# Kernel tuning notes

Measured on AMD Instinct MI355X. Metric: run time of the kernel, lower is better.

Reference implementation:

```python
import jax
import jax.numpy as jnp
from jax import lax
import numpy as np

D_MODEL = 1024
BATCH = 2
SEQ = 16384
DEPTH = 4

GRID_W = 64
CTX_LEN = 256
HEAD_DIM = 64
SCALE = HEAD_DIM ** -0.5
ROPE_HALF = HEAD_DIM // 2
ROPE_FREQS = HEAD_DIM // 4
ROPE_THETA = 10000.0
Q_BLOCK = 128
A_HEADS = 8
A_KV_HEADS = 2
B_HEADS = 8
B_KV_HEADS = 2
WINDOW = 128
C_HEADS = 8
NA_ROWS = 8
NA_COLS = 16
D_HEADS = 8
DECAY_LORA = 64
ICLR_LORA = 64
GATE_LORA = 128
GN_EPS = 64e-5
RMS_EPS = 1e-6
NEG_INF = -1e30
FFN_HIDDEN = -(-8 * D_MODEL // (3 * 256)) * 256

A_Q = A_HEADS * HEAD_DIM
A_KV = A_KV_HEADS * HEAD_DIM
B_Q = B_HEADS * HEAD_DIM
B_KV = B_KV_HEADS * HEAD_DIM
C_W = C_HEADS * HEAD_DIM
D_W = D_HEADS * HEAD_DIM
EVEN_WIDTHS = (A_Q, A_KV, A_KV, B_Q, B_KV, B_KV)
EVEN_IN = A_Q + 2 * A_KV + B_Q + 2 * B_KV
EVEN_MIX = A_Q + B_Q
D_SHIFT_W = 3 * D_W + DECAY_LORA + ICLR_LORA + GATE_LORA
ODD_IN = 3 * C_W + D_SHIFT_W
ODD_MIX = C_W + D_W
N_EVEN = (DEPTH + 1) // 2
N_ODD = DEPTH // 2


def _split(t, widths):
    return jnp.split(t, [int(o) for o in np.cumsum(widths)[:-1]], axis=-1)


def rms_norm(t, gain):
    tf = t.astype(jnp.float32)
    tf = tf * lax.rsqrt(jnp.mean(tf * tf, axis=-1, keepdims=True) + RMS_EPS)
    return (tf * gain.astype(jnp.float32)).astype(t.dtype)


def modulate(t, shift, scale):
    return t * (1 + scale) + shift


def heads(t, n):
    return t.reshape(t.shape[:-1] + (n, HEAD_DIM))


def group(q, n_kv):
    return q.reshape(q.shape[:2] + (n_kv, q.shape[2] // n_kv, HEAD_DIM))


def axial_rope_tables(n_tokens):
    t = jnp.arange(n_tokens, dtype=jnp.int32)
    row = (t // GRID_W).astype(jnp.float32)
    col = (t % GRID_W).astype(jnp.float32)
    inv = ROPE_THETA ** (-jnp.arange(ROPE_FREQS, dtype=jnp.float32) / ROPE_FREQS)
    ang = jnp.concatenate([row[:, None] * inv, col[:, None] * inv], axis=-1)
    return jnp.cos(ang), jnp.sin(ang)


def apply_rope(t, cos, sin):
    c = cos[None, :, None, :].astype(t.dtype)
    s = sin[None, :, None, :].astype(t.dtype)
    t1, t2 = t[..., :ROPE_HALF], t[..., ROPE_HALF:]
    return jnp.concatenate([t1 * c - t2 * s, t1 * s + t2 * c], axis=-1)


def _sink_column(sink, shape):
    col = sink.astype(jnp.float32).reshape(1, shape[1], shape[2], 1, 1)
    return jnp.broadcast_to(col, shape[:-1] + (1,))


def dense_attention(q, k, v, sink=None):
    B, L, HKV, G, _ = q.shape
    n = k.shape[1]
    s = jnp.einsum('bqkgd,bnkd->bkgqn', q, k, preferred_element_type=jnp.float32) * SCALE
    if sink is not None:
        s = jnp.concatenate([s, _sink_column(sink, s.shape)], axis=-1)
    p = jax.nn.softmax(s, axis=-1)[..., :n].astype(v.dtype)
    return jnp.einsum('bkgqn,bnkd->bqkgd', p, v).reshape(B, L, HKV * G * HEAD_DIM)


def global_attention(q, k, v, kc, vc):
    B, S, HKV, G, _ = q.shape
    nblk = S // Q_BLOCK
    keys = jnp.concatenate([k, kc], axis=1)
    vals = jnp.concatenate([v, vc], axis=1)
    qb = jnp.moveaxis(q.reshape(B, nblk, Q_BLOCK, HKV, G, HEAD_DIM), 1, 0)

    def block(qblk):
        s = jnp.einsum('bqkgd,bnkd->bkgqn', qblk, keys, preferred_element_type=jnp.float32) * SCALE
        p = jax.nn.softmax(s, axis=-1).astype(vals.dtype)
        return jnp.einsum('bkgqn,bnkd->bqkgd', p, vals)

    o = lax.map(block, qb)
    return jnp.moveaxis(o, 0, 1).reshape(B, S, HKV * G * HEAD_DIM)


def window_attention(q, k, v, kc, vc, sink):
    B, S, HKV, G, _ = q.shape
    nblk = S // Q_BLOCK
    span = Q_BLOCK + 2 * WINDOW
    n_ctx = kc.shape[1]
    pad = ((0, 0), (WINDOW, WINDOW), (0, 0), (0, 0))
    kp, vp = jnp.pad(k, pad), jnp.pad(v, pad)
    qb = jnp.moveaxis(q.reshape(B, nblk, Q_BLOCK, HKV, G, HEAD_DIM), 1, 0)
    qi = jnp.arange(Q_BLOCK)[:, None]
    kj = jnp.arange(span)[None, :]
    band = jnp.abs(kj - WINDOW - qi) <= WINDOW

    def block(args):
        qblk, start = args
        ks = lax.dynamic_slice_in_dim(kp, start, span, axis=1)
        vs = lax.dynamic_slice_in_dim(vp, start, span, axis=1)
        pos = start - WINDOW + kj
        valid = band & (pos >= 0) & (pos < S)
        s_loc = jnp.einsum('bqkgd,bnkd->bkgqn', qblk, ks, preferred_element_type=jnp.float32) * SCALE
        s_loc = jnp.where(valid, s_loc, NEG_INF)
        s_ctx = jnp.einsum('bqkgd,bnkd->bkgqn', qblk, kc, preferred_element_type=jnp.float32) * SCALE
        s = jnp.concatenate([s_loc, s_ctx, _sink_column(sink, s_loc.shape)], axis=-1)
        p = jax.nn.softmax(s, axis=-1).astype(v.dtype)
        return (jnp.einsum('bkgqn,bnkd->bqkgd', p[..., :span], vs)
                + jnp.einsum('bkgqn,bnkd->bqkgd', p[..., span:span + n_ctx], vc))

    o = lax.map(block, (qb, jnp.arange(nblk) * Q_BLOCK))
    return jnp.moveaxis(o, 0, 1).reshape(B, S, HKV * G * HEAD_DIM)


def neighborhood_attention(q, k, v, kc, vc, rpb):
    B, S, H, _ = q.shape
    rows = S // GRID_W
    kr = min(NA_ROWS, rows)
    n_loc = kr * NA_COLS
    qg = jnp.moveaxis(q.reshape(B, rows, GRID_W, H, HEAD_DIM), 1, 0)
    kg = k.reshape(B, rows, GRID_W, H, HEAD_DIM)
    vg = v.reshape(B, rows, GRID_W, H, HEAD_DIM)
    col = jnp.arange(GRID_W)
    col_idx = jnp.clip(col - NA_COLS // 2, 0, GRID_W - NA_COLS)[:, None] + jnp.arange(NA_COLS)[None, :]
    dcol = col_idx - col[:, None] + NA_COLS - 1
    row_start = jnp.clip(jnp.arange(rows) - kr // 2, 0, rows - kr)

    def block(args):
        q_row, r, rs = args
        ks = lax.dynamic_slice_in_dim(kg, rs, kr, axis=1)[:, :, col_idx]
        vs = lax.dynamic_slice_in_dim(vg, rs, kr, axis=1)[:, :, col_idx]
        drow = rs + jnp.arange(kr) - r + NA_ROWS - 1
        bias = rpb[:, drow[None, :, None], dcol[:, None, :]].astype(jnp.float32)
        s_loc = jnp.einsum('bchd,bicjhd->bhcij', q_row, ks, preferred_element_type=jnp.float32) * SCALE + bias
        s_ctx = jnp.einsum('bchd,bnhd->bhcn', q_row, kc, preferred_element_type=jnp.float32) * SCALE
        s = jnp.concatenate([s_loc.reshape(B, H, GRID_W, n_loc), s_ctx], axis=-1)
        p = jax.nn.softmax(s, axis=-1).astype(v.dtype)
        p_loc = p[..., :n_loc].reshape(B, H, GRID_W, kr, NA_COLS)
        return (jnp.einsum('bhcij,bicjhd->bchd', p_loc, vs)
                + jnp.einsum('bhcn,bnhd->bchd', p[..., n_loc:], vc))

    o = lax.map(block, (qg, jnp.arange(rows), row_start))
    return jnp.moveaxis(o, 0, 1).reshape(B, S, H * HEAD_DIM)


def centred_shift_mix(z, mu):
    zp = jnp.pad(z, ((0, 0), (1, 1), (0, 0)))
    return z + (0.5 * (zp[:, :-2] + zp[:, 2:]) - z) * mu


def rwkv7_inputs(zd, w0, w2, a0, a2, g2, k_k, k_a):
    r, k, v, wd, ad, gd = _split(zd, (D_W, D_W, D_W, DECAY_LORA, ICLR_LORA, GATE_LORA))
    g = jax.nn.sigmoid(gd) @ g2
    kk = heads(k * k_k, D_HEADS).astype(jnp.float32)
    kk = kk / jnp.maximum(jnp.sqrt(jnp.sum(kk * kk, axis=-1, keepdims=True)), 1e-12)
    decay, kd, av = [], [], []
    for d in range(2):
        w = -jax.nn.softplus(-(w0[d] + jnp.tanh(wd) @ w2[d])) - 0.5
        a = jax.nn.sigmoid(a0[d] + ad @ a2[d])
        decay.append(heads(jnp.exp(-jnp.exp(w.astype(jnp.float32))), D_HEADS))
        kd.append(heads(k * (1 + (a - 1) * k_a), D_HEADS))
        av.append(heads(a, D_HEADS))
    return {"r": heads(r, D_HEADS), "v": heads(v, D_HEADS), "kk": kk, "g": g,
            "decay": decay, "k": kd, "a": av}


def wkv7_scan(state0, p, d, reverse, emit):
    seq = [p["decay"][d], p["k"][d], p["v"], p["kk"], p["a"][d]] + ([p["r"]] if emit else [])
    xs = tuple(jnp.moveaxis(t.astype(jnp.float32), 1, 0) for t in seq)

    def step(S, inp):
        w_t, k_t, v_t, kk_t, a_t = inp[:5]
        sa = jnp.einsum('bhvk,bhk->bhv', S, kk_t)
        S = (S * w_t[:, :, None, :] - sa[..., None] * (kk_t * a_t)[:, :, None, :]
             + v_t[..., None] * k_t[:, :, None, :])
        return S, (jnp.einsum('bhvk,bhk->bhv', S, inp[5]) if emit else None)

    S, ys = lax.scan(step, state0, xs, reverse=reverse)
    return S, (jnp.moveaxis(ys, 0, 1) if emit else None)


def rwkv7_readout(y, p, r_k, ln_w, ln_b):
    B, L, H, N = y.shape
    mean = jnp.mean(y, axis=-1, keepdims=True)
    var = jnp.mean(jnp.square(y - mean), axis=-1, keepdims=True)
    yn = ((y - mean) * lax.rsqrt(var + GN_EPS)).reshape(B, L, H * N)
    yn = yn * ln_w.astype(jnp.float32) + ln_b.astype(jnp.float32)
    r = p["r"].astype(jnp.float32)
    ksum = (p["k"][0] + p["k"][1]).astype(jnp.float32)
    bonus = jnp.sum(r * ksum * r_k.astype(jnp.float32), axis=-1, keepdims=True) * p["v"].astype(jnp.float32)
    return (yn + bonus.reshape(B, L, H * N)) * p["g"].astype(jnp.float32)


def even_mixer(h, hc, w_in, w_out, q_gain, k_gain, sink, cos, sin, need_ctx):
    qa, ka, va, qb, kb, vb = _split(h @ w_in, EVEN_WIDTHS)
    qca, kca, vca, qcb, kcb, vcb = _split(hc @ w_in, EVEN_WIDTHS)
    qa = apply_rope(rms_norm(heads(qa, A_HEADS), q_gain), cos, sin)
    ka = apply_rope(rms_norm(heads(ka, A_KV_HEADS), k_gain), cos, sin)
    kca = rms_norm(heads(kca, A_KV_HEADS), k_gain)
    va, vca = heads(va, A_KV_HEADS), heads(vca, A_KV_HEADS)
    qb = apply_rope(heads(qb, B_HEADS), cos, sin)
    kb = apply_rope(heads(kb, B_KV_HEADS), cos, sin)
    kcb, vb, vcb = heads(kcb, B_KV_HEADS), heads(vb, B_KV_HEADS), heads(vcb, B_KV_HEADS)
    y_a = global_attention(group(qa, A_KV_HEADS), ka, va, kca, vca)
    y_b = window_attention(group(qb, B_KV_HEADS), kb, vb, kcb, vcb, sink)
    y = jnp.concatenate([y_a, y_b], axis=-1) @ w_out
    if not need_ctx:
        return y, None
    qca = rms_norm(heads(qca, A_HEADS), q_gain)
    yc_a = dense_attention(group(qca, A_KV_HEADS), kca, vca)
    yc_b = dense_attention(group(heads(qcb, B_HEADS), B_KV_HEADS), kcb, vcb, sink)
    return y, jnp.concatenate([yc_a, yc_b], axis=-1) @ w_out


def odd_mixer(h, hc, w_in, w_out, rpb, mu, w0, w2, a0, a2, g2, k_k, k_a, r_k, ln_w, ln_b, need_ctx):
    q, k, v, zd = _split(h @ w_in, (C_W, C_W, C_W, D_SHIFT_W))
    qc, kc, vc, zdc = _split(hc @ w_in, (C_W, C_W, C_W, D_SHIFT_W))
# ... rest of the reference not shown
```

## Files before the change

### kernel.hip

```cpp
#include <hip/hip_runtime.h>
#include <hip/hip_cooperative_groups.h>
#include <cstdio>
#include <cstdint>
namespace cg = cooperative_groups;

#define DEV __device__ __forceinline__
typedef unsigned short u16;
typedef short bf16x8 __attribute__((ext_vector_type(8)));
typedef float f32x4 __attribute__((ext_vector_type(4)));
typedef const __attribute__((address_space(4))) float* cfp;
typedef const __attribute__((address_space(4))) unsigned* cup;

constexpr int DM = 1024, NB = 2, SEQ = 16384, NCTX = 256, RPB = SEQ + NCTX, MROWS = NB * RPB;
constexpr int FFH = 2816, ZDW = 1792;
constexpr float LOG2E = 1.4426950408889634f;
constexpr int NTHR = 512, NWAVE = 8;
constexpr int LDS_BYTES = 132096;

constexpr size_t MiB = 1u << 20;
constexpr size_t OFF_MOD = 0;
constexpr size_t OFF_ROPE = 512 * 1024;
constexpr size_t OFF_XC = 1 * MiB;
constexpr size_t OFF_WB = 3 * MiB;
constexpr size_t OFF_AO = 29 * MiB;
// ... 944 lines not shown
            for (int e = 0; e < 8; ++e) zs[e] = z[e] + (0.5f * (a[e] + c[e]) - z[e]) * mm[e];
            if (j == 0) *(uint4*)(R + (size_t)pp * 512 + ch) = pack8(zs);
            else if (j == 1) {
                const float4 k0 = *(const float4*)(kkw + ch - 512), k1 = *(const float4*)(kkw + ch - 512 + 4);
                const float kw[8] = {k0.x, k0.y, k0.z, k0.w, k1.x, k1.y, k1.z, k1.w};
                float t[8], ss = 0.f;
#pragma unroll
                for (int e = 0; e < 8; ++e) { t[e] = zs[e] * kw[e]; ss += t[e] * t[e]; }
                ss += __shfl_xor(ss, 1); ss += __shfl_xor(ss, 2); ss += __shfl_xor(ss, 4);
                const float inv = 1.f / fmaxf(sqrtf(ss), 1e-12f);
#pragma unroll
                for (int e = 0; e < 8; ++e) t[e] *= inv;
                *(uint4*)(KK + (size_t)pp * 512 + ch - 512) = pack8(t);
            } else if (j == 2) *(uint4*)(V + (size_t)pp * 512 + ch - 1024) = pack8(zs);
            else {
                float o[8];
#pragma unroll
                for (int e = 0; e < 8; ++e) o[e] = (lane < 8) ? tanhf(zs[e]) : (lane < 16) ? zs[e] : sigmoidf_(zs[e]);
                *(uint4*)(LA + (size_t)pp * 256 + ch - 1536) = pack8(o);
            }
        }
    }
}
struct EpiDecay { float* DEC; const float* w0; int d;
    DEV void operator()(int r, int c, float v, float) const {
        const float x = -(w0[c] + v); const float sp = x > 20.f ? x : log1pf(expf(x)); const float w = -sp - 0.5f;
        DEC[((size_t)r * 2 + d) * 512 + c] = expf(-expf(w)); } };
struct EpiIclr { u16* KD; u16* BQ; const u16* KK; const u16* ZDb; const float* a0; const float* ka; const float* muk; int d;
    DEV void operator()(int r, int c, float v, float) const {
        const float a = sigmoidf_(a0[c] + v);
        const float k = shiftmix_at(ZDb, r, 512 + c, muk[c]);
        KD[((size_t)r * 2 + d) * 512 + c] = (u16)f2bf(k * (1.f + (a - 1.f) * ka[c]));
        BQ[((size_t)r * 2 + d) * 512 + c] = (u16)f2bf(bf2f(KK[(size_t)r * 512 + c]) * a); } };
struct EpiGate { u16* G; DEV void operator()(int r, int c, float v, float) const { G[(size_t)r * 512 + c] = (u16)f2bf(v); } };

DEV int pos_to_pp(int s, int d) { return (s < NCTX) ? (d ? SEQ + NCTX - 1 - s : SEQ + s) : (d ? SEQ - 1 - (s - NCTX) : s - NCTX); }
struct StepV { float d; unsigned a; unsigned b; float v; };
DEV StepV load_step(const float* DEC, const u16* KD, const u16* BQ, const u16* KK, const u16* R, const u16* V, int pp, int h, int d, int lane) {
    const size_t e1 = (size_t)pp * 512 + h * 64, e2 = ((size_t)pp * 2 + d) * 512 + h * 64;
    StepV s;
    s.d = DEC[e2 + lane];
    s.a = (lane < 32) ? ((const unsigned*)(KD + e2))[lane] : ((const unsigned*)(BQ + e2))[lane - 32];
    s.b = (lane < 32) ? ((const unsigned*)(KK + e1))[lane] : ((const unsigned*)(R + e1))[lane - 32];
    s.v = bf2f(V[e1 + lane]);
    return s;
}
typedef float f32x2 __attribute__((ext_vector_type(2)));
constexpr int SSLOT = 320;
typedef __attribute__((address_space(3))) float* ldsf;
typedef const __attribute__((address_space(3))) f32x4* lds4;
DEV void stage_step(ldsf slot, const StepV& s, int lane) {
    slot[lane] = s.d;
    *(__attribute__((address_space(3))) f32x2*)(slot + 64 + 2 * lane) = (f32x2){bflo(s.a), bfhi(s.a)};
    *(__attribute__((address_space(3))) f32x2*)(slot + 192 + 2 * lane) = (f32x2){bflo(s.b), bfhi(s.b)};
}
#define LO2(v) ((f32x2){(v)[0], (v)[1]})
#define HI2(v) ((f32x2){(v)[2], (v)[3]})
template <int MODE>
DEV float scan_step(f32x2 (&S)[32], ldsf sl, float vv) {
    lds4 D = (lds4)sl;
    f32x2 sa = {0.f, 0.f}, sb = {0.f, 0.f};
#pragma unroll
    for (int q = 0; q < 16; ++q) { const f32x4 k4 = D[48 + q]; sa += S[2 * q] * LO2(k4); sb += S[2 * q + 1] * HI2(k4);
        if ((q & 3) == 3) asm volatile("" : "+v"(D), "+v"(sa), "+v"(sb)); }
    const float nsa = -((sa[0] + sa[1]) + (sb[0] + sb[1]));
    const f32x2 nsa2 = {nsa, nsa}, vv2 = {vv, vv};
    f32x2 y = {0.f, 0.f}, z = {0.f, 0.f};
#pragma unroll
    for (int q = 0; q < 16; ++q) {
        const f32x4 d4 = D[q], b4 = D[32 + q];
        f32x2 t0 = nsa2 * LO2(b4), t1 = nsa2 * HI2(b4);
        if (MODE >= 1) { const f32x4 kd4 = D[16 + q]; t0 += vv2 * LO2(kd4); t1 += vv2 * HI2(kd4); }
        S[2 * q] = S[2 * q] * LO2(d4) + t0; S[2 * q + 1] = S[2 * q + 1] * HI2(d4) + t1;
        if (MODE == 2) { const f32x4 r4 = D[64 + q]; y += S[2 * q] * LO2(r4); z += S[2 * q + 1] * HI2(r4); }
        else y += S[2 * q + 1];
        if ((q & 1) == 1) asm volatile("" : "+v"(D), "+v"(y), "+v"(z), "+v"(S[2 * q + 1]));
    }
    return (y[0] + y[1]) + (z[0] + z[1]);
}
DEV void scan_step_pu(f32x2 (&P)[32], f32x2 (&U)[32], ldsf sl, float vv) {
    lds4 D = (lds4)sl;
    f32x2 pa = {0.f, 0.f}, pb = {0.f, 0.f}, ua = {0.f, 0.f}, ub = {0.f, 0.f};
#pragma unroll
    for (int q = 0; q < 16; ++q) { const f32x4 k4 = D[48 + q];
        pa += P[2 * q] * LO2(k4); pb += P[2 * q + 1] * HI2(k4); ua += U[2 * q] * LO2(k4); ub += U[2 * q + 1] * HI2(k4);
        if ((q & 3) == 3) asm volatile("" : "+v"(D), "+v"(pa), "+v"(pb), "+v"(ua), "+v"(ub)); }
    const float nsp = -((pa[0] + pa[1]) + (pb[0] + pb[1])), nsu = -((ua[0] + ua[1]) + (ub[0] + ub[1]));
    const f32x2 nsp2 = {nsp, nsp}, nsu2 = {nsu, nsu}, vv2 = {vv, vv};
#pragma unroll
    for (int q = 0; q < 16; ++q) {
        const f32x4 d4 = D[q], b4 = D[32 + q], kd4 = D[16 + q];
        P[2 * q] = P[2 * q] * LO2(d4) + nsp2 * LO2(b4); P[2 * q + 1] = P[2 * q + 1] * HI2(d4) + nsp2 * HI2(b4);
        U[2 * q] = U[2 * q] * LO2(d4) + (vv2 * LO2(kd4) + nsu2 * LO2(b4)); U[2 * q + 1] = U[2 * q + 1] * HI2(d4) + (vv2 * HI2(kd4) + nsu2 * HI2(b4));
        asm volatile("" : "+v"(D), "+v"(P[2 * q]), "+v"(P[2 * q + 1]), "+v"(U[2 * q]), "+v"(U[2 * q + 1]));
    }
}
DEV void phase_scan1(PPtr p, char* lds) {
    const int tid = tidx(), lane = tid & 63, wv = __builtin_amdgcn_readfirstlane(tid >> 6), gw = blockIdx.x * NWAVE + wv, ngw = gridDim.x * NWAVE;
    const float* DEC = (const float*)(p->ws + OFF_DEC); const u16* KD = (const u16*)(p->ws + OFF_KD); const u16* BQ = (const u16*)(p->ws + OFF_BQ);
    const u16* KK = (const u16*)(p->ws + OFF_KK); const u16* R = (const u16*)(p->ws + OFF_R); const u16* V = (const u16*)(p->ws + OFF_V);
    float* PU = (float*)(p->ws + OFF_PU);
    ldsf ring = (ldsf)lds + wv * (3 * SSLOT);
    for (int task = gw; task < 16 * NCH; task += ngw) {
        const int seq = task >> 7, c = task & 127, h = seq >> 1, d = seq & 1;
#define LD(st) load_step(DEC, KD, BQ, KK, R, V, pos_to_pp(c * CLEN + min((st), CLEN - 1), d), h, d, lane)
        f32x2 P[32], U[32];
        float lnf = (float)lane; asm volatile("" : "+v"(lnf));
#pragma unroll
        for (int j = 0; j < 32; ++j) { P[j] = (f32x2){fmaxf(1.f - fabsf(lnf - (float)(2 * j)), 0.f), fmaxf(1.f - fabsf(lnf - (float)(2 * j + 1)), 0.f)}; U[j] = (f32x2){0.f, 0.f}; }
        float vvA, vvB;
        { const StepV s0 = LD(0), s1 = LD(1); stage_step(ring, s0, lane); stage_step(ring + SSLOT, s1, lane); vvA = s0.v; vvB = s1.v; }
        StepV g0 = LD(2), g1 = LD(3), g2 = LD(4), g3 = LD(5);
        int cs = 0, ns = 2;
#pragma unroll 1
        for (int st = 0; st < CLEN; ++st) {
            scan_step_pu(P, U, ring + cs * SSLOT, vvA);
            stage_step(ring + ns * SSLOT, g0, lane);
            vvA = vvB; vvB = g0.v; g0 = g1; g1 = g2; g2 = g3; g3 = LD(st + 6);
            cs = (cs == 2) ? 0 : cs + 1; ns = (ns == 2) ? 0 : ns + 1;
        }
#undef LD
        float4* o = (float4*)(PU + ((size_t)task * 2) * 4096 + lane * 64);
#pragma unroll
        for (int j = 0; j < 16; ++j) { o[j] = (float4){P[2 * j][0], P[2 * j][1], P[2 * j + 1][0], P[2 * j + 1][1]}; o[1024 + j] = (float4){U[2 * j][0], U[2 * j][1], U[2 * j + 1][0], U[2 * j + 1][1]}; }
    }
}
#define S2_PLOAD(ent_, lo, hi) do { const float4* s_ = (const float4*)((ent_) + prow * 64 + pcol); lo = s_[0]; hi = s_[1]; } while (0)
#define S2_ULOAD(ent_, u_) do { const float* s_ = (ent_) + 4096; _Pragma("unroll") for (int t_ = 0; t_ < 2; ++t_) _Pragma("unroll") for (int j_ = 0; j_ < 4; ++j_) u_[t_][j_] = s_[(16 * rt + 4 * q + j_) * 64 + 16 * (ct0 + t_) + r]; } while (0)
#define S2_CSTORE(dst_, a0_, a1_) do { float* d_ = (dst_); _Pragma("unroll") for (int j_ = 0; j_ < 4; ++j_) { d_[(16 * rt + 4 * q + j_) * 64 + 16 * ct0 + r] = a0_[j_]; d_[(16 * rt + 4 * q + j_) * 64 + 16 * ct0 + 16 + r] = a1_[j_]; } } while (0)
#define S2_LSTORE(dst_, a0_, a1_) do { float* d_ = (dst_); _Pragma("unroll") for (int j_ = 0; j_ < 4; ++j_) { d_[(16 * rt + 4 * q + j_) * 68 + 16 * ct0 + r] = a0_[j_]; d_[(16 * rt + 4 * q + j_) * 68 + 16 * ct0 + 16 + r] = a1_[j_]; } } while (0)
DEV void phase_scan2a(PPtr p, char* lds) {
    if (blockIdx.x >= 128) return;
    const int tid = tidx(), lane = tid & 63, w = __builtin_amdgcn_readfirstlane(tid >> 6), seq = blockIdx.x >> 3, g = blockIdx.x & 7;
    float* sX = (float*)lds; float* sZ = sX + 2 * 64 * 68; float* sP = sZ + 2 * 64 * 68;
    float* PUg = (float*)(p->ws + OFF_PU) + (size_t)(seq * NCH + 16 * g) * 8192;
    float* TOT = (float*)(p->ws + OFF_LA) + (size_t)(seq * 8 + g) * 8192;
    const int rt = w >> 1, ct0 = (w & 1) * 2, r = lane & 15, q = lane >> 4;
    const int prow = tid >> 3, pcol = (tid & 7) * 8;
    for (int i = tid; i < 64 * 68; i += NTHR) { const int row = i / 68, col = i - row * 68; sX[i] = (row == col) ? 1.f : 0.f; sZ[i] = 0.f; }
    float4 pa0, pa1, pb0, pb1;
    { float4 t0, t1; S2_PLOAD(PUg, t0, t1); *(float4*)(sP + prow * 68 + pcol) = t0; *(float4*)(sP + prow * 68 + pcol + 4) = t1; }
    S2_PLOAD(PUg + 8192, pa0, pa1); S2_PLOAD(PUg + 2 * 8192, pb0, pb1);
    float ua[2][4], ub[2][4];
    S2_ULOAD(PUg, ua); S2_ULOAD(PUg + 8192, ub);
    __syncthreads();
    for (int jj = 0; jj < 16; ++jj) {
        const int cur = jj & 1;
        f32x4 x0 = {0.f, 0.f, 0.f, 0.f}, x1 = {0.f, 0.f, 0.f, 0.f};
        f32x4 z0 = {ua[0][0], ua[0][1], ua[0][2], ua[0][3]}, z1 = {ua[1][0], ua[1][1], ua[1][2], ua[1][3]};
        const float* Xc = sX + cur * (64 * 68); const float* Zc = sZ + cur * (64 * 68); const float* Pc = sP + cur * (64 * 68);
#pragma unroll
        for (int ks = 0; ks < 16; ++ks) {
            const float ax = Xc[(16 * rt + r) * 68 + 4 * ks + q], az = Zc[(16 * rt + r) * 68 + 4 * ks + q];
            const float b0 = Pc[(4 * ks + q) * 68 + 16 * ct0 + r], b1 = Pc[(4 * ks + q) * 68 + 16 * ct0 + 16 + r];
            x0 = __builtin_amdgcn_mfma_f32_16x16x4f32(ax, b0, x0, 0, 0, 0); x1 = __builtin_amdgcn_mfma_f32_16x16x4f32(ax, b1, x1, 0, 0, 0);
            z0 = __builtin_amdgcn_mfma_f32_16x16x4f32(az, b0, z0, 0, 0, 0); z1 = __builtin_amdgcn_mfma_f32_16x16x4f32(az, b1, z1, 0, 0, 0);
        }
        S2_LSTORE(sX + (cur ^ 1) * (64 * 68), x0, x1); S2_LSTORE(sZ + (cur ^ 1) * (64 * 68), z0, z1);
        S2_CSTORE(PUg + (size_t)jj * 8192, x0, x1); S2_CSTORE(PUg + (size_t)jj * 8192 + 4096, z0, z1);
        if (jj == 15) { S2_CSTORE(TOT, x0, x1); S2_CSTORE(TOT + 4096, z0, z1); }
        { float* Pn = sP + (cur ^ 1) * (64 * 68); *(float4*)(Pn + prow * 68 + pcol) = pa0; *(float4*)(Pn + prow * 68 + pcol + 4) = pa1; }
        pa0 = pb0; pa1 = pb1;
        S2_PLOAD(PUg + (size_t)min(jj + 3, 15) * 8192, pb0, pb1);
#pragma unroll
        for (int t = 0; t < 2; ++t)
#pragma unroll
            for (int j = 0; j < 4; ++j) ua[t][j] = ub[t][j];
        if (jj + 2 < 16) S2_ULOAD(PUg + (size_t)(jj + 2) * 8192, ub);
        __syncthreads();
    }
}
DEV void phase_scan2b(PPtr p, char* lds) {
    if (blockIdx.x >= 128) return;
    const int tid = tidx(), lane = tid & 63, w = __builtin_amdgcn_readfirstlane(tid >> 6), seq = blockIdx.x >> 3, g = blockIdx.x & 7;
    float* sS = (float*)lds; float* sP = sS + 2 * 64 * 68;
    float* PUg = (float*)(p->ws + OFF_PU) + (size_t)(seq * NCH + 16 * g) * 8192;
    float* TOTs = (float*)(p->ws + OFF_LA) + (size_t)(seq * 8) * 8192;
    const int rt = w >> 1, ct0 = (w & 1) * 2, r = lane & 15, q = lane >> 4;
    const int prow = tid >> 3, pcol = (tid & 7) * 8;
    const int T = g + 16;
#define S2_ENT(t_) ((min((t_), T - 1) < g) ? TOTs + (size_t)min((t_), T - 1) * 8192 : PUg + (size_t)(min((t_), T - 1) - g) * 8192)
    for (int i = tid; i < 64 * 68; i += NTHR) sS[i] = 0.f;
    float4 pa0, pa1, pb0, pb1;
    { float4 t0, t1; S2_PLOAD(S2_ENT(0), t0, t1); *(float4*)(sP + prow * 68 + pcol) = t0; *(float4*)(sP + prow * 68 + pcol + 4) = t1; }
    S2_PLOAD(S2_ENT(1), pa0, pa1); S2_PLOAD(S2_ENT(2), pb0, pb1);
    float ua[2][4], ub[2][4];
    S2_ULOAD(S2_ENT(0), ua); S2_ULOAD(S2_ENT(1), ub);
    f32x4 m0 = {0.f, 0.f, 0.f, 0.f}, m1 = {0.f, 0.f, 0.f, 0.f};
    int sb = 0;
    __syncthreads();
    for (int t = 0; t < T; ++t) {
        const int cur = t & 1; const bool chain = t < g;
        if (!chain) S2_CSTORE(PUg + (size_t)(t - g) * 8192 + 4096, m0, m1);
        f32x4 a0 = {ua[0][0], ua[0][1], ua[0][2], ua[0][3]}, a1 = {ua[1][0], ua[1][1], ua[1][2], ua[1][3]};
        const float* Sc = sS + sb * (64 * 68); const float* Pc = sP + cur * (64 * 68);
#pragma unroll
        for (int ks = 0; ks < 16; ++ks) {
            const float av = Sc[(16 * rt + r) * 68 + 4 * ks + q];
            const float b0 = Pc[(4 * ks + q) * 68 + 16 * ct0 + r], b1 = Pc[(4 * ks + q) * 68 + 16 * ct0 + 16 + r];
            a0 = __builtin_amdgcn_mfma_f32_16x16x4f32(av, b0, a0, 0, 0, 0);
            a1 = __builtin_amdgcn_mfma_f32_16x16x4f32(av, b1, a1, 0, 0, 0);
        }
        m0 = a0; m1 = a1;
        if (chain) { S2_LSTORE(sS + (sb ^ 1) * (64 * 68), a0, a1); sb ^= 1; }
        { float* Pn = sP + (cur ^ 1) * (64 * 68); *(float4*)(Pn + prow * 68 + pcol) = pa0; *(float4*)(Pn + prow * 68 + pcol + 4) = pa1; }
        pa0 = pb0; pa1 = pb1;
        S2_PLOAD(S2_ENT(t + 3), pb0, pb1);
#pragma unroll
        for (int u = 0; u < 2; ++u)
#pragma unroll
            for (int j = 0; j < 4; ++j) ua[u][j] = ub[u][j];
        if (t + 2 < T) S2_ULOAD(S2_ENT(t + 2), ub);
        __syncthreads();
    }
#undef S2_ENT
}
DEV void phase_scan3(PPtr p, char* lds) {
    const int tid = tidx(), lane = tid & 63, wv = __builtin_amdgcn_readfirstlane(tid >> 6), gw = blockIdx.x * NWAVE + wv, ngw = gridDim.x * NWAVE;
    const float* DEC = (const float*)(p->ws + OFF_DEC); const u16* KD = (const u16*)(p->ws + OFF_KD); const u16* BQ = (const u16*)(p->ws + OFF_BQ);
    const u16* KK = (const u16*)(p->ws + OFF_KK); const u16* R = (const u16*)(p->ws + OFF_R); const u16* V = (const u16*)(p->ws + OFF_V);
    const float* PU = (const float*)(p->ws + OFF_PU);
    ldsf ring = (ldsf)lds + wv * (3 * SSLOT);
    for (int task = gw; task < 16 * NCH; task += ngw) {
        const int seq = task >> 7, c = task & 127, h = seq >> 1, d = seq & 1;
        float* Yd = (float*)(p->ws + (d ? OFF_ZD : OFF_Y0));
        f32x2 S[32];
        {
            const float4* si = (const float4*)(PU + ((size_t)task * 2 + 1) * 4096 + lane * 64);
#pragma unroll
            for (int j = 0; j < 16; ++j) { const float4 t = si[j]; S[2 * j] = (f32x2){t.x, t.y}; S[2 * j + 1] = (f32x2){t.z, t.w}; }
        }
#define LD(st) load_step(DEC, KD, BQ, KK, R, V, pos_to_pp(c * CLEN + min((st), CLEN - 1), d), h, d, lane)
#define YADD(st, y) (Yd[(size_t)pos_to_pp(c * CLEN + (st), d) * 512 + h * 64 + lane] = (y))
        float vvA, vvB;
        { const StepV s0 = LD(0), s1 = LD(1); stage_step(ring, s0, lane); stage_step(ring + SSLOT, s1, lane); vvA = s0.v; vvB = s1.v; }
        StepV g0 = LD(2), g1 = LD(3), g2 = LD(4), g3 = LD(5);
        int cs = 0, ns = 2;
#pragma unroll 1
        for (int st = 0; st < CLEN; ++st) {
            const float y = scan_step<2>(S, ring + cs * SSLOT, vvA); YADD(st, y);
            stage_step(ring + ns * SSLOT, g0, lane);
            vvA = vvB; vvB = g0.v; g0 = g1; g1 = g2; g2 = g3; g3 = LD(st + 6);
            cs = (cs == 2) ? 0 : cs + 1; ns = (ns == 2) ? 0 : ns + 1;
        }
#undef LD
#undef YADD
    }
}
DEV void phase_readout(PPtr p, int li, int bb) {
    const int tid = tidx(), lane = tid & 63, gw = blockIdx.x * NWAVE + (tid >> 6), ngw = gridDim.x * NWAVE;
    const float* Y0 = (const float*)(p->ws + OFF_Y0);
    const u16* KD = (const u16*)(p->ws + OFF_KD); const u16* R = (const u16*)(p->ws + OFF_R); const u16* V = (const u16*)(p->ws + OFF_V); const u16* G = (const u16*)(p->ws + OFF_G);
    const float* rk = p->in[24] + li * 512; const float* lnw = p->in[25] + li * 512; const float* lnb = p->in[26] + li * 512;
    u16* AO = (u16*)(p->ws + OFF_AO);
    const int c = 8 * lane;
    float rkv[8], lw[8], lb[8];
    { const float4 a = *(const float4*)(rk + c), b = *(const float4*)(rk + c + 4); rkv[0] = a.x; rkv[1] = a.y; rkv[2] = a.z; rkv[3] = a.w; rkv[4] = b.x; rkv[5] = b.y; rkv[6] = b.z; rkv[7] = b.w; }
    { const float4 a = *(const float4*)(lnw + c), b = *(const float4*)(lnw + c + 4); lw[0] = a.x; lw[1] = a.y; lw[2] = a.z; lw[3] = a.w; lw[4] = b.x; lw[5] = b.y; lw[6] = b.z; lw[7] = b.w; }
    { const float4 a = *(const float4*)(lnb + c), b = *(const float4*)(lnb + c + 4); lb[0] = a.x; lb[1] = a.y; lb[2] = a.z; lb[3] = a.w; lb[4] = b.x; lb[5] = b.y; lb[6] = b.z; lb[7] = b.w; }
    for (int pp = gw; pp < RPB; pp += ngw) {
        const size_t m = (size_t)bb * RPB + pp, e = (size_t)pp * 512 + c;
        const float* Y1 = (const float*)(p->ws + OFF_ZD);
        const float4 ya = *(const float4*)(Y0 + e), yb = *(const float4*)(Y0 + e + 4), yc = *(const float4*)(Y1 + e), yd = *(const float4*)(Y1 + e + 4);
        const float y[8] = {ya.x + yc.x, ya.y + yc.y, ya.z + yc.z, ya.w + yc.w, yb.x + yd.x, yb.y + yd.y, yb.z + yd.z, yb.w + yd.w};
        float r[8], k0[8], k1[8], v[8], g[8];
        unpack8(*(const uint4*)(R + e), r); unpack8(*(const uint4*)(KD + ((size_t)pp * 2) * 512 + c), k0); unpack8(*(const uint4*)(KD + ((size_t)pp * 2 + 1) * 512 + c), k1);
        unpack8(*(const uint4*)(V + e), v); unpack8(*(const uint4*)(G + e), g);
        float sm = 0.f, bs = 0.f;
#pragma unroll
        for (int j = 0; j < 8; ++j) { sm += y[j]; bs += r[j] * (k0[j] + k1[j]) * rkv[j]; }
        sm += __shfl_xor(sm, 1); sm += __shfl_xor(sm, 2); sm += __shfl_xor(sm, 4);
        bs += __shfl_xor(bs, 1); bs += __shfl_xor(bs, 2); bs += __shfl_xor(bs, 4);
        const float mean = sm * (1.f / 64.f);
        float vs = 0.f;
#pragma unroll
        for (int j = 0; j < 8; ++j) { const float dv = y[j] - mean; vs += dv * dv; }
        vs += __shfl_xor(vs, 1); vs += __shfl_xor(vs, 2); vs += __shfl_xor(vs, 4);
        const float rstd = rsqrtf(vs * (1.f / 64.f) + 64e-5f);
        float o[8];
#pragma unroll
        for (int j = 0; j < 8; ++j) o[j] = ((y[j] - mean) * rstd * lw[j] + lb[j] + bs * v[j]) * g[j];
        *(uint4*)(AO + m * DM + 512 + c) = pack8(o);
    }
}
DEV void phase_final(PPtr p) {
    const int lane = tidx() & 63, gw = blockIdx.x * NWAVE + (tidx() >> 6), ngw = gridDim.x * NWAVE;
    const float* gain = p->in[29];
    for (int m = gw; m < NB * SEQ; m += ngw) {
        float4* xr = (float4*)(p->out + (size_t)m * DM);
        float4 v[4]; float ss = 0.f;
#pragma unroll
        for (int j = 0; j < 4; ++j) { v[j] = xr[lane + 64 * j]; ss += v[j].x * v[j].x + v[j].y * v[j].y + v[j].z * v[j].z + v[j].w * v[j].w; }
        ss = wave_sum(ss);
        const float rstd = rsqrtf(ss * (1.f / DM) + 1e-6f);
#pragma unroll
        for (int j = 0; j < 4; ++j) {
            const float4 g = *(const float4*)(gain + (lane + 64 * j) * 4);
            float4 o; o.x = v[j].x * rstd * g.x; o.y = v[j].y * rstd * g.y; o.z = v[j].z * rstd * g.z; o.w = v[j].w * rstd * g.w;
            xr[lane + 64 * j] = o;
        }
    }
}

constexpr size_t OFF_BAR = 768 * 1024;
DEV void gbar(PPtr kp_, unsigned& nbar) {
    asm volatile("s_waitcnt vmcnt(0)" ::: "memory");
    __syncthreads();
    if (threadIdx.x == 0) {
        unsigned* ctr = (unsigned*)(kp_->ws + OFF_BAR);
        __builtin_amdgcn_fence(__ATOMIC_RELEASE, "agent");
        asm volatile("s_waitcnt vmcnt(0)" ::: "memory");
        ++nbar;
        __hip_atomic_fetch_add(ctr, 1u, __ATOMIC_RELAXED, __HIP_MEMORY_SCOPE_AGENT);
        const unsigned target = nbar * gridDim.x;
        while (__hip_atomic_load(ctr, __ATOMIC_RELAXED, __HIP_MEMORY_SCOPE_AGENT) < target) __builtin_amdgcn_s_sleep(1);
        __builtin_amdgcn_fence(__ATOMIC_ACQUIRE, "agent");
        asm volatile("s_waitcnt vmcnt(0)" ::: "memory");
    }
    __syncthreads();
}
#define p launder(kp)
#define SYNC() gbar(launder(kp), nbar)
template <int bb>
DEV void do_rwkv_batch(PPtr kp, unsigned& nbar, char* lds, int li) {
    unsigned char* ws = launder(kp)->ws;
    u16* ZD = (u16*)(ws + OFF_ZD);
                phase_rwkv_prep(p, li, bb); SYNC();
                const u16* LA = (const u16*)(ws + OFF_LA); const u16* ZDb = ZD + (size_t)bb * RPB * ZDW;
                { pg8::EpiLoraT e{(float*)(ws + OFF_DEC), (u16*)(ws + OFF_KD), (u16*)(ws + OFF_BQ), (u16*)(ws + OFF_G), (const u16*)(ws + OFF_KK), ZDb,
                                  p->in[17] + (size_t)li * 1024, p->in[19] + (size_t)li * 1024, p->in[23] + li * 512, p->in[16] + li * ZDW + 512};
                  int kl_ = 256; asm volatile("" : "+s"(kl_));
                  pg8::Gemm g_{(const pg8::bf16_t*)LA, (const pg8::bf16_t*)(ws + OFF_PU), RPB, 2560, kl_}; pg8::StaticOrder S_; S_.init(RPB, 2560, (int)gridDim.x, (int)blockIdx.x);
                  pg8::gemm_phase<pg8::EpiLoraT, pg8::StaticOrder, true, true>((PG8_LAS unsigned char*)lds, g_, S_, e); }
                SYNC();
                phase_scan1(p, lds); SYNC();
                phase_scan2a(p, lds); SYNC();
                phase_scan2b(p, lds); SYNC();
                phase_scan3(p, lds); SYNC();
                phase_readout(p, li, bb); SYNC();
            }
template <int layer>
DEV void do_layer(PPtr kp, unsigned& nbar, char* lds) {
    unsigned char* ws = launder(kp)->ws;
    const float* mod = (const float*)(ws + OFF_MOD);
    u16* HN = (u16*)(ws + OFF_HN); u16* AO = (u16*)(ws + OFF_AO); u16* RAW = (u16*)(ws + OFF_RAW); u16* ZD = (u16*)(ws + OFF_ZD);
        const int li = layer >> 1;
        const float* lmod = mod + (size_t)layer * 3 * 6144;
        phase_wprep(p, layer, lds); phase_normmod(p, layer, 0); SYNC();
        const pg8::bf16_t* WB = (const pg8::bf16_t*)(ws + OFF_WB);
#define GEMM8(A_, B_, N_, K_, E_) do { pg8::Gemm g_{(const pg8::bf16_t*)(A_), (B_), MROWS, (N_), (K_)}; pg8::StaticOrder S_; S_.init(MROWS, (N_), (int)gridDim.x, (int)blockIdx.x); \
            pg8::gemm_phase<decltype(E_), pg8::StaticOrder, true, true>((PG8_LAS unsigned char*)lds, g_, S_, E_); } while (0)
#define GEMM8L(A_, B_, N_, K_, E_) do { pg8::Gemm g_{(const pg8::bf16_t*)(A_), (B_), MROWS, (N_), (K_)}; pg8::LatentOrder S_; S_.init((N_), (int)gridDim.x, (int)blockIdx.x); \
            pg8::gemm_phase<decltype(E_), pg8::LatentOrder, true, true>((PG8_LAS unsigned char*)lds, g_, S_, E_); } while (0)
        if (!(layer & 1)) {
            { pg8::EpiStoreT e{RAW, 1536, 1 << 30, RAW, 1536}; GEMM8(HN, WB + WB_IN, 1536, DM, e); } SYNC();
            phase_even_post(p, li); SYNC();
            phase_attn_even(p, li, lds); SYNC();
            { pg8::EpiResidT e{p, lmod + 2048}; GEMM8(AO, WB + WB_OUT, DM, DM, e); } SYNC();
        } else {
            { pg8::EpiStoreT e{RAW, 1536, 1536, ZD, ZDW}; GEMM8(HN, WB + WB_IN, 3328, DM, e); } SYNC();
            phase_attn_odd(p, li, lds); SYNC();
            do_rwkv_batch<0>(kp, nbar, lds, li);
            do_rwkv_batch<1>(kp, nbar, lds, li);
            if (layer == 3) { pg8::EpiResidT e{p, lmod + 2048}; GEMM8L(AO, WB + WB_OUT, DM, DM, e); }
            else { pg8::EpiResidT e{p, lmod + 2048}; GEMM8(AO, WB + WB_OUT, DM, DM, e); }
            SYNC();
        }
        phase_normmod(p, layer, 1); SYNC();
        if (layer == 3) { pg8::EpiSwigluT e{RAW}; GEMM8L(HN, WB + WB_F1, 5632, DM, e); }
        else { pg8::EpiSwigluT e{RAW}; GEMM8(HN, WB + WB_F1, 5632, DM, e); }
        SYNC();
        if (layer == 3) { pg8::EpiResidT e{p, lmod + 5120}; GEMM8L(RAW, WB + WB_F2, DM, FFH, e); }
        else { pg8::EpiResidT e{p, lmod + 5120}; GEMM8(RAW, WB + WB_F2, DM, FFH, e); }
        SYNC();
    }
__global__ void __launch_bounds__(NTHR) mega(Params p_unused) {
    PPtr kp = (PPtr)__builtin_amdgcn_kernarg_segment_ptr();
    extern __shared__ __attribute__((aligned(16))) char lds[];
    cg::grid_group grid = cg::this_grid();
    unsigned nbar = 0;
    grid.sync();
    phase_init(p, lds); SYNC();
    do_layer<0>(kp, nbar, lds);
    do_layer<1>(kp, nbar, lds);
    do_layer<2>(kp, nbar, lds);
    do_layer<3>(kp, nbar, lds);
    phase_final(p);
}
#undef p
#undef SYNC

extern "C" void kernel_launch(void* const* d_in, const int* in_sizes, int n_in, void* d_out, int out_size, void* d_ws, size_t ws_size, hipStream_t stream) {
    static int grid = 0;
    if (grid == 0) {
        if (n_in != 30 || ws_size < WS_NEED || out_size != NB * SEQ * DM) { fprintf(stderr, "kernel_launch: unexpected problem shape (n_in %d ws %zu out %d)\n", n_in, ws_size, out_size); grid = -1; return; }
        int dev = 0, cus = 0, per_cu = 0;
        hipGetDevice(&dev);
        hipDeviceGetAttribute(&cus, hipDeviceAttributeMultiprocessorCount, dev);
        hipFuncSetAttribute((const void*)mega, hipFuncAttributeMaxDynamicSharedMemorySize, LDS_BYTES);
        hipOccupancyMaxActiveBlocksPerMultiprocessor(&per_cu, (const void*)mega, NTHR, LDS_BYTES);
        if (per_cu < 1) per_cu = 1;
        if (per_cu > 1) per_cu = 1;
        grid = cus * per_cu;
    }
    if (grid < 0) return;
    Params p{};
    for (int i = 0; i < 30; ++i) p.in[i] = (const float*)d_in[i];
    p.out = (float*)d_out; p.ws = (unsigned char*)d_ws;
    hipMemsetAsync((char*)d_ws + OFF_BAR, 0, 256, stream);
    void* args[] = {&p};
    hipError_t e = hipLaunchCooperativeKernel((const void*)mega, dim3(grid), dim3(NTHR), args, LDS_BYTES, stream);
    if (e != hipSuccess) fprintf(stderr, "cooperative launch failed: %s (grid %d)\n", hipGetErrorString(e), grid);
}
```

Measured before the change: 11.28 ms.

## Replace flat grid barrier with hierarchical per-XCD barrier

Swaps the single-counter grid barrier for a two-level barrier. Blocks first synchronize with others on the same XCD, then one leader per XCD synchronizes at a top-level counter. Per-XCD membership counts are discovered once and cached in the tail of LDS. The aim is to reduce atomic contention and cross-die traffic on the many grid-wide syncs. It adds spin timeouts that could silently break ordering, and it risks LDS overlap with phases that use the full allocation.

```diff
diff --git a/kernel.hip b/kernel.hip
--- a/kernel.hip
+++ b/kernel.hip
@@ -1270,6 +1270,76 @@
     }
 }
 
+#define LAS __attribute__((address_space(3)))
+#define XB_TMO      128
+#define XB_XCNT(j)  (256  + 64 * (j))
+#define XB_XSUB(j)  (1280 + 64 * (j))
+#define XB_XGEN(j)  (2304 + 64 * (j))
+#define XB_TOP      3328
+#define XB_TOPGEN   3392
+#define XCD_BAR_WORDS 3456
+#define XB_SPIN_CAP (1u << 18)
+
+__device__ __forceinline__ unsigned xb_ld(unsigned* p)              { return __hip_atomic_load(p, __ATOMIC_RELAXED, __HIP_MEMORY_SCOPE_AGENT); }
+__device__ __forceinline__ unsigned xb_add(unsigned* p, unsigned v) { return __hip_atomic_fetch_add(p, v, __ATOMIC_RELAXED, __HIP_MEMORY_SCOPE_AGENT); }
+__device__ __forceinline__ unsigned xb_xcc_id() { return (unsigned)__builtin_amdgcn_s_getreg((3 << 11) | 20) & 0xFu; }
+#define XB_SPIN(cond, bar) do { unsigned _sp = 0; while (cond) { __builtin_amdgcn_s_sleep(1); \
+    if ((++_sp & 255u) == 0u) { if (xb_ld(&(bar)[XB_TMO])) break; if (_sp > XB_SPIN_CAP) { atomicAdd(&(bar)[XB_TMO], 1u); break; } } } } while (0)
+
+struct XcdBarrier {
+    unsigned* bar; unsigned x;
+    volatile LAS unsigned* st;
+};
+
+__device__ __forceinline__ XcdBarrier xcd_barrier_post(unsigned* bar, volatile LAS unsigned* st) {
+    XcdBarrier b; b.bar = bar; b.x = xb_xcc_id(); b.st = st;
+    if (threadIdx.x == 0) (void)xb_add(&bar[XB_XCNT(b.x)], 1u);
+    return b;
+}
+__device__ __forceinline__ void xcd_barrier_complete(unsigned* bar, unsigned x, unsigned& nloc, unsigned& nx) {
+    const unsigned G = gridDim.x * gridDim.y * gridDim.z;
+    unsigned sum, cnt, mine, sp = 0u;
+    for (;;) {
+        sum = 0u; cnt = 0u; mine = 0u;
+#pragma unroll
+        for (unsigned j = 0; j < 16; ++j) { const unsigned c = xb_ld(&bar[XB_XCNT(j)]); sum += c; cnt += (c > 0u) ? 1u : 0u; mine = (j == x) ? c : mine; }
+        if (sum == G) break;
+        __builtin_amdgcn_s_sleep(1);
+        if ((++sp & 255u) == 0u) { if (xb_ld(&bar[XB_TMO])) break; if (sp > XB_SPIN_CAP) { atomicAdd(&bar[XB_TMO], 1u); break; } }
+    }
+    nloc = mine > 0u ? mine : 1u; nx = cnt > 0u ? cnt : 1u;
+}
+
+__device__ __forceinline__ void xcd_barrier(const XcdBarrier& b) {
+    asm volatile("s_waitcnt vmcnt(0)" ::: "memory");
+    __syncthreads();
+    if (threadIdx.x == 0) {
+        unsigned* bar = b.bar;
+        __builtin_amdgcn_s_waitcnt(0);
+        unsigned nloc = b.st[0], nx = b.st[1];
+        if (nloc == 0u) { xcd_barrier_complete(bar, b.x, nloc, nx); b.st[0] = nloc; b.st[1] = nx; }
+        const unsigned old = xb_add(&bar[XB_XSUB(b.x)], 1u);
+        const unsigned gen = old / nloc;
+        if (old + 1u == (gen + 1u) * nloc) {
+            __builtin_amdgcn_fence(__ATOMIC_RELEASE, "agent");
+            asm volatile("s_waitcnt vmcnt(0)" ::: "memory");
+            const unsigned og = xb_add(&bar[XB_TOP], 1u);
+            const unsigned tg = og / nx;
+            if (og + 1u == (tg + 1u) * nx) xb_add(&bar[XB_TOPGEN], 1u);
+            else XB_SPIN(xb_ld(&bar[XB_TOPGEN]) == tg, bar);
+            __builtin_amdgcn_fence(__ATOMIC_ACQUIRE, "agent");
+            xb_add(&bar[XB_XGEN(b.x)], 1u);
+            asm volatile("s_waitcnt vmcnt(0)" ::: "memory");
+        } else {
+            XB_SPIN(xb_ld(&bar[XB_XGEN(b.x)]) == gen, bar);
+            __builtin_amdgcn_fence(__ATOMIC_ACQUIRE, "agent");
+            asm volatile("s_waitcnt vmcnt(0)" ::: "memory");
+        }
+    }
+    __syncthreads();
+}
+
+
 constexpr size_t OFF_BAR = 768 * 1024;
 DEV void gbar(PPtr kp_, unsigned& nbar) {
     asm volatile("s_waitcnt vmcnt(0)" ::: "memory");
@@ -1288,9 +1358,9 @@
     __syncthreads();
 }
 #define p launder(kp)
-#define SYNC() gbar(launder(kp), nbar)
+#define SYNC() xcd_barrier(nbar)
 template <int bb>
-DEV void do_rwkv_batch(PPtr kp, unsigned& nbar, char* lds, int li) {
+DEV void do_rwkv_batch(PPtr kp, const XcdBarrier& nbar, char* lds, int li) {
     unsigned char* ws = launder(kp)->ws;
     u16* ZD = (u16*)(ws + OFF_ZD);
                 phase_rwkv_prep(p, li, bb); SYNC();
@@ -1308,7 +1378,7 @@
                 phase_readout(p, li, bb); SYNC();
             }
 template <int layer>
-DEV void do_layer(PPtr kp, unsigned& nbar, char* lds) {
+DEV void do_layer(PPtr kp, const XcdBarrier& nbar, char* lds) {
     unsigned char* ws = launder(kp)->ws;
     const float* mod = (const float*)(ws + OFF_MOD);
     u16* HN = (u16*)(ws + OFF_HN); u16* AO = (u16*)(ws + OFF_AO); u16* RAW = (u16*)(ws + OFF_RAW); u16* ZD = (u16*)(ws + OFF_ZD);
@@ -1346,7 +1416,10 @@
     PPtr kp = (PPtr)__builtin_amdgcn_kernarg_segment_ptr();
     extern __shared__ __attribute__((aligned(16))) char lds[];
     cg::grid_group grid = cg::this_grid();
-    unsigned nbar = 0;
+    volatile LAS unsigned* xst = (volatile LAS unsigned*)((LAS char*)lds + (LDS_BYTES - 16));
+    if (threadIdx.x < 4) xst[threadIdx.x] = 0u;
+    __syncthreads();
+    const XcdBarrier nbar = xcd_barrier_post((unsigned*)(launder(kp)->ws + OFF_BAR), xst);
     grid.sync();
     phase_init(p, lds); SYNC();
     do_layer<0>(kp, nbar, lds);
@@ -1375,7 +1448,7 @@
     Params p{};
     for (int i = 0; i < 30; ++i) p.in[i] = (const float*)d_in[i];
     p.out = (float*)d_out; p.ws = (unsigned char*)d_ws;
-    hipMemsetAsync((char*)d_ws + OFF_BAR, 0, 256, stream);
+    hipMemsetAsync((char*)d_ws + OFF_BAR, 0, XCD_BAR_WORDS * 4, stream);
     void* args[] = {&p};
     hipError_t e = hipLaunchCooperativeKernel((const void*)mega, dim3(grid), dim3(NTHR), args, LDS_BYTES, stream);
     if (e != hipSuccess) fprintf(stderr, "cooperative launch failed: %s (grid %d)\n", hipGetErrorString(e), grid);
```

Measured after the change: 10.55 ms. 1.07x faster.
